# Optimization experiments

Hardware: AMD Instinct MI355X
Metric: run time of the kernel (lower is better)

The kernel has to match this reference:

```python
import math
import jax
import jax.numpy as jnp
from jax import lax
import numpy as np

D_MODEL = 1024
BATCH = 8
SEQ = 8192
DEPTH = 2

GRID_W = 64
HEAD_DIM = 64
N_BRANCH = 4
BRANCH_W = 512
A_HEADS = 4
A_QK_W = A_HEADS * 2 * HEAD_DIM
A_V_W = A_HEADS * 2 * HEAD_DIM
B_PATTERNS = ((128, 1), (512, 4), (2048, 16))
B_HEADS = 8
B_QBLOCK = 64
B_W = B_HEADS * HEAD_DIM
C_HEADS = 8
C_W = C_HEADS * HEAD_DIM
NA_KH = 8
NA_KW = 16
NA_COLBLOCK = 16
NA_COLSPAN = 32
D_HEADS = 8
D_KV_HEADS = 2
D_Q_W = D_HEADS * HEAD_DIM
D_KV_W = D_KV_HEADS * HEAD_DIM
ROPE_THETA = 10000.0
Q_BLOCK = 128
D_FF = 4 * D_MODEL
GATE_W = N_BRANCH * D_MODEL
IN_W = 2 * A_QK_W + A_V_W + 3 * B_W * 3 + 3 * C_W + D_Q_W + 2 * D_KV_W + GATE_W
EPS = 1e-6
NEG_INF = -1e30
F32 = jnp.float32


def rms_norm(x, g):
    xf = x.astype(F32)
    y = xf * lax.rsqrt(jnp.mean(xf * xf, axis=-1, keepdims=True) + EPS)
    return (y * g.astype(F32)).astype(x.dtype)


def alibi_slopes(n):
    return jnp.asarray(np.array([2.0 ** (-8.0 * (i + 1) / n) for i in range(n)], dtype=np.float32))


def split_cols(x, sizes):
    points, acc = [], 0
    for s in sizes[:-1]:
        acc += s
        points.append(acc)
    return jnp.split(x, points, axis=-1)


def diff_attention(q, k, v, lam, subln_g, out_scale):
    B_, S, H = q.shape[:3]
    nb = S // Q_BLOCK
    slopes = alibi_slopes(H)
    pos = jnp.arange(S)
    scale = HEAD_DIM ** -0.5
    qb = q.reshape(B_, nb, Q_BLOCK, H, 2, HEAD_DIM).transpose(1, 0, 2, 3, 4, 5)

    def block(args):
        i, qi = args
        tq = i * Q_BLOCK + jnp.arange(Q_BLOCK)
        dist = jnp.abs(tq[:, None] - pos[None, :]).astype(F32)
        bias = -slopes[:, None, None] * dist[None]
        s = jnp.einsum('bqhcd,bshcd->bhcqs', qi, k, preferred_element_type=F32) * scale
        p = jax.nn.softmax(s + bias[None, :, None], axis=-1)
        a = p[:, :, 0] - lam * p[:, :, 1]
        return jnp.einsum('bhqs,bshe->bqhe', a.astype(v.dtype), v)

    o = lax.map(block, (jnp.arange(nb), qb))
    o = o.transpose(1, 0, 2, 3, 4).reshape(B_, S, H, 2 * HEAD_DIM)
    o = rms_norm(o, subln_g) * out_scale
    return o.reshape(B_, S, H * 2 * HEAD_DIM)


def dilated_pattern(q, k, v, dil, radius, slopes):
    B_, S, H, Dh = q.shape
    L = S // dil
    nb = -(-L // B_QBLOCK)
    Lp = nb * B_QBLOCK
    pad = Lp - L

    def to_sub(x):
        return x.reshape(B_, L, dil, H, Dh).transpose(0, 2, 1, 3, 4)

    qs = jnp.pad(to_sub(q), ((0, 0), (0, 0), (0, pad), (0, 0), (0, 0)))
    ks = jnp.pad(to_sub(k), ((0, 0), (0, 0), (radius, pad + radius), (0, 0), (0, 0)))
    vs = jnp.pad(to_sub(v), ((0, 0), (0, 0), (radius, pad + radius), (0, 0), (0, 0)))
    span = B_QBLOCK + 2 * radius
    kidx = jnp.arange(nb)[:, None] * B_QBLOCK + jnp.arange(span)[None, :]
    kb = ks[:, :, kidx]
    vb = vs[:, :, kidx]
    qb = qs.reshape(B_, dil, nb, B_QBLOCK, H, Dh)
    qpos = jnp.arange(Lp).reshape(nb, B_QBLOCK)
    kpos = kidx - radius
    rel = kpos[:, None, :] - qpos[:, :, None]
    valid = (jnp.abs(rel) <= radius) & (kpos[:, None, :] >= 0) & (kpos[:, None, :] < L)
    dist = (jnp.abs(rel) * dil).astype(F32)
    bias = -slopes[None, :, None, None] * dist[:, None]
    s = jnp.einsum('bjnqhd,bjnkhd->bjnhqk', qb, kb, preferred_element_type=F32) * (Dh ** -0.5) + bias
    s = jnp.where(valid[:, None], s, NEG_INF)
    m = jnp.max(s, axis=-1)
    p = jnp.exp(s - m[..., None])
    den = jnp.sum(p, axis=-1)
    o = jnp.einsum('bjnhqk,bjnkhd->bjnqhd', p.astype(v.dtype), vb, preferred_element_type=F32)
    o = o / den.transpose(0, 1, 2, 4, 3)[..., None]
    o = o.reshape(B_, dil, Lp, H, Dh)[:, :, :L].transpose(0, 2, 1, 3, 4).reshape(B_, S, H, Dh)

    def back(t):
        t = t.transpose(0, 1, 2, 4, 3).reshape(B_, dil, Lp, H)[:, :, :L]
        return t.transpose(0, 2, 1, 3).reshape(B_, S, H)

    return o, back(m), back(den)


def dilated_mixture(b_qkv):
    B_, S = b_qkv.shape[:2]
    slopes = alibi_slopes(B_HEADS)
    outs, ms, dens = [], [], []
    for g, (window, dil) in enumerate(B_PATTERNS):
        o, m, den = dilated_pattern(b_qkv[:, :, g, 0], b_qkv[:, :, g, 1], b_qkv[:, :, g, 2],
                                    dil, window // (2 * dil), slopes)
        outs.append(o)
        ms.append(m)
        dens.append(den)
    m_star = jnp.max(jnp.stack(ms), axis=0)
    ws = [d * jnp.exp(m - m_star) for d, m in zip(dens, ms)]
    num = ws[0][..., None] * outs[0]
    tot = ws[0]
    for w, o in zip(ws[1:], outs[1:]):
        num = num + w[..., None] * o
        tot = tot + w
    out = num / tot[..., None]
    return out.astype(b_qkv.dtype).reshape(B_, S, B_W)


def neighbourhood_attention(q, k, v, rpb):
    B_, S, H, Dh = q.shape
    rows = S // GRID_W
    kh = min(NA_KH, rows)
    ncb = GRID_W // NA_COLBLOCK
    K = kh * NA_COLSPAN
    qg = q.reshape(B_, rows, GRID_W, H, Dh)
    kg = k.reshape(B_, rows, GRID_W, H, Dh)
    vg = v.reshape(B_, rows, GRID_W, H, Dh)
    qcol = jnp.arange(GRID_W).reshape(ncb, NA_COLBLOCK)
    qstart = jnp.clip(qcol - NA_KW // 2, 0, GRID_W - NA_KW)
    kstart = jnp.clip(jnp.arange(ncb) * NA_COLBLOCK - NA_KW // 2, 0, GRID_W - NA_COLSPAN)
    kcol = kstart[:, None] + jnp.arange(NA_COLSPAN)[None, :]
    col_ok = (kcol[:, None, :] >= qstart[:, :, None]) & (kcol[:, None, :] < qstart[:, :, None] + NA_KW)
    mask = jnp.broadcast_to(col_ok[:, :, None, :], (ncb, NA_COLBLOCK, kh, NA_COLSPAN)).reshape(ncb, NA_COLBLOCK, K)
    col_idx = jnp.clip(kcol[:, None, :] - qcol[:, :, None] + NA_KW - 1, 0, 2 * NA_KW - 2)

    def row_fn(r):
        rs = jnp.clip(r - kh // 2, 0, rows - kh)
        kr = lax.dynamic_slice_in_dim(kg, rs, kh, axis=1)[:, :, kcol]
        vr = lax.dynamic_slice_in_dim(vg, rs, kh, axis=1)[:, :, kcol]
        kr = kr.transpose(0, 2, 1, 3, 4, 5).reshape(B_, ncb, K, H, Dh)
        vr = vr.transpose(0, 2, 1, 3, 4, 5).reshape(B_, ncb, K, H, Dh)
        qr = lax.dynamic_index_in_dim(qg, r, axis=1, keepdims=False).reshape(B_, ncb, NA_COLBLOCK, H, Dh)
        row_idx = rs + jnp.arange(kh) - r + NA_KH - 1
        bias = rpb[:, row_idx[None, None, :, None], col_idx[:, :, None, :]]
        bias = bias.reshape(H, ncb, NA_COLBLOCK, K).astype(F32)
        s = jnp.einsum('bcqhd,bckhd->bhcqk', qr, kr, preferred_element_type=F32) * (Dh ** -0.5) + bias[None]
        s = jnp.where(mask[None, None], s, NEG_INF)
        p = jax.nn.softmax(s, axis=-1)
        o = jnp.einsum('bhcqk,bckhd->bcqhd', p.astype(vr.dtype), vr)
        return o.reshape(B_, GRID_W, H, Dh)

    o = lax.map(row_fn, jnp.arange(rows))
    return o.transpose(1, 0, 2, 3, 4).reshape(B_, S, H * Dh)


def _rotate(x, pos):
    n = x.shape[-1] // 2
    inv = ROPE_THETA ** (-jnp.arange(n, dtype=F32) / n)
    ang = pos.astype(F32)[:, None] * inv[None, :]
    cos = jnp.cos(ang)[None, :, None, :]
    sin = jnp.sin(ang)[None, :, None, :]
    x1, x2 = x[..., :n], x[..., n:]
    return jnp.concatenate([x1 * cos - x2 * sin, x2 * cos + x1 * sin], axis=-1)


def axial_rope(x, row_pos, col_pos):
    xf = x.astype(F32)
    half = x.shape[-1] // 2
    out = jnp.concatenate([_rotate(xf[..., :half], row_pos), _rotate(xf[..., half:], col_pos)], axis=-1)
    return out.astype(x.dtype)


def gqa_attention(q, k, v):
    B_, S, Hq, Dh = q.shape
    Hkv = k.shape[2]
    rep = Hq // Hkv
    nb = S // Q_BLOCK
    qb = q.reshape(B_, nb, Q_BLOCK, Hkv, rep, Dh).transpose(1, 0, 2, 3, 4, 5)

    def block(qi):
        s = jnp.einsum('bqgrd,bsgd->bgrqs', qi, k, preferred_element_type=F32) * (Dh ** -0.5)
        p = jax.nn.softmax(s, axis=-1)
        return jnp.einsum('bgrqs,bsgd->bqgrd', p.astype(v.dtype), v)

    o = lax.map(block, qb)
    return o.transpose(1, 0, 2, 3, 4, 5).reshape(B_, S, Hq * Dh)


def setup_inputs(seed: int = 0) -> dict:
    key = jax.random.key(seed)
    ks = jax.random.split(key, 14)

    def nrm(k, shape, scale):
        return scale * jax.random.normal(k, shape, F32)

    return {
        'x': nrm(ks[0], (BATCH, SEQ, D_MODEL), 1.0),
        'norm_mix': 1.0 + nrm(ks[1], (DEPTH, D_MODEL), 0.05),
        'w_in': nrm(ks[2], (DEPTH, D_MODEL, IN_W), D_MODEL ** -0.5),
        'b_gate': nrm(ks[3], (DEPTH, GATE_W), 0.1),
        'diff_lambda': nrm(ks[4], (DEPTH, 4, HEAD_DIM), 0.1),
        'diff_subln': 1.0 + nrm(ks[5], (DEPTH, 2 * HEAD_DIM), 0.05),
        'na_rpb': nrm(ks[6], (DEPTH, C_HEADS, 2 * NA_KH - 1, 2 * NA_KW - 1), 0.1),
        'qk_norm': 1.0 + nrm(ks[7], (DEPTH, 2, HEAD_DIM), 0.05),
        'w_branch': nrm(ks[8], (DEPTH, N_BRANCH, BRANCH_W, D_MODEL), BRANCH_W ** -0.5),
        'w_out': nrm(ks[9], (DEPTH, D_MODEL, D_MODEL), D_MODEL ** -0.5),
        'norm_ffn': 1.0 + nrm(ks[10], (DEPTH, D_MODEL), 0.05),
        'w_ff1': nrm(ks[11], (DEPTH, D_MODEL, D_FF), D_MODEL ** -0.5),
        'w_ff2': nrm(ks[12], (DEPTH, D_FF, D_MODEL), D_FF ** -0.5),
        'norm_final': 1.0 + nrm(ks[13], (D_MODEL,), 0.05),
    }


def reference(x, norm_mix, w_in, b_gate, diff_lambda, diff_subln, na_rpb, qk_norm, w_branch, w_out,
              norm_ffn, w_ff1, w_ff2, norm_final):
    B_, S, _ = x.shape
    pos = jnp.arange(S)
    row_pos = pos // GRID_W
    col_pos = pos % GRID_W
    sizes = [A_QK_W, A_QK_W, A_V_W, len(B_PATTERNS) * 3 * B_W, C_W, C_W, C_W, D_Q_W, D_KV_W, D_KV_W, GATE_W]
    for l in range(DEPTH):
        h = rms_norm(x, norm_mix[l])
        proj = jnp.einsum('bsd,de->bse', h, w_in[l])
        a_q, a_k, a_v, b_qkv, c_q, c_k, c_v, d_q, d_k, d_v, gate = split_cols(proj, sizes)

        lamp = diff_lambda[l].astype(F32)
        lam_init = 0.8 - 0.6 * math.exp(-0.3 * l)
        lam = jnp.exp(jnp.sum(lamp[0] * lamp[1])) - jnp.exp(jnp.sum(lamp[2] * lamp[3])) + lam_init
        y_a = diff_attention(a_q.reshape(B_, S, A_HEADS, 2, HEAD_DIM), a_k.reshape(B_, S, A_HEADS, 2, HEAD_DIM),
                             a_v.reshape(B_, S, A_HEADS, 2 * HEAD_DIM), lam, diff_subln[l], 1.0 - lam_init)

        y_b = dilated_mixture(b_qkv.reshape(B_, S, len(B_PATTERNS), 3, B_HEADS, HEAD_DIM))

        y_c = neighbourhood_attention(c_q.reshape(B_, S, C_HEADS, HEAD_DIM), c_k.reshape(B_, S, C_HEADS, HEAD_DIM),
                                      c_v.reshape(B_, S, C_HEADS, HEAD_DIM), na_rpb[l])

        qd = axial_rope(rms_norm(d_q.reshape(B_, S, D_HEADS, HEAD_DIM), qk_norm[l, 0]), row_pos, col_pos)
        kd = axial_rope(rms_norm(d_k.reshape(B_, S, D_KV_HEADS, HEAD_DIM), qk_norm[l, 1]), row_pos, col_pos)
        y_d = gqa_attention(qd, kd, d_v.reshape(B_, S, D_KV_HEADS, HEAD_DIM))

# ... rest of the reference not shown
```

## Files before the change

kernel.hip:

```cpp
#include <hip/hip_runtime.h>
#include <hip/hip_cooperative_groups.h>
#include <hip/hip_bf16.h>
#include <cstdio>
#include <cstdint>
#include <cmath>
namespace cg = cooperative_groups;

constexpr int BATCH = 8, SEQ = 8192, DM = 1024, NTOK = BATCH * SEQ, INW = 12544, DFF = 4096, DEPTH = 2;
constexpr int GB = 2, TG = GB * SEQ, NGRP = BATCH / GB;
constexpr float EPS = 1e-6f;
constexpr float LOG2E = 1.4426950408889634f;
constexpr float C2 = 0.125f * LOG2E;
constexpr int COL_AQ = 0, COL_AK = 512, COL_AV = 1024, COL_B = 1536, COL_CQ = 6144, COL_CK = 6656, COL_CV = 7168, COL_DQ = 7680, COL_DK = 8192, COL_DV = 8320, COL_GATE = 8448;
constexpr size_t MiB = 1u << 20;
constexpr size_t WS_WIN = 0, WS_WBR = 49 * MiB, WS_WOUT = 57 * MiB, WS_W1 = 61 * MiB, WS_W2 = 77 * MiB, WS_STAT = 93 * MiB, WS_H = 96 * MiB, WS_ATMP = 128 * MiB,
                 WS_BTMP = 160 * MiB, WS_Y = 208 * MiB, WS_MERGED = 272 * MiB, WS_Z = 304 * MiB, WS_PROJ = 432 * MiB, WS_NRM = 824 * MiB, WS_BAR = 824 * MiB + 512 * 1024, WS_END = 825 * MiB;
constexpr int LDS_BYTES = 147456, TAB_OFF = 131072, MISC_OFF = 147072;

#define LAS __attribute__((address_space(3)))
typedef unsigned short bf16_t;
typedef short bf16x8 __attribute__((ext_vector_type(8)));
typedef float f32x4 __attribute__((ext_vector_type(4)));
typedef unsigned u32x4 __attribute__((ext_vector_type(4)));
typedef unsigned u32x2 __attribute__((ext_vector_type(2)));

__device__ __forceinline__ unsigned f2bf(float f) { unsigned u = __builtin_bit_cast(unsigned, f); return (u + 0x7fffu + ((u >> 16) & 1u)) >> 16; }
__device__ __forceinline__ unsigned pk2(float lo, float hi) { return f2bf(lo) | (f2bf(hi) << 16); }
__device__ __forceinline__ float bflo(unsigned w) { return __uint_as_float(w << 16); }
__device__ __forceinline__ float bfhi(unsigned w) { return __uint_as_float(w & 0xffff0000u); }
__device__ __forceinline__ float wave_sum(float v) {
#pragma unroll
    for (int o = 1; o < 64; o <<= 1) v += __shfl_xor(v, o);
    return v;
}

namespace pg8 {
constexpr int BM = 256, BK = 64, HALF = 128, HTB = HALF * BK * 2, STAGE_BYTES = 8 * HTB, NXCD = 8, WGM = 8;
__host__ __device__ __forceinline__ int lds_byte(int r, int c) { const int st = (r >> 4) * 2 + (c >> 5), rr = r & 15, cc = c & 31, ob = rr * 64 + cc * 2; return st * 1024 + (ob ^ (((ob >> 9) & 1) << 5)); }
__host__ __device__ __forceinline__ void stage_rc(int b, int& R, int& C) { const int st = b / 1024, sb = b % 1024, swz = sb ^ (((sb >> 9) & 1) << 5); R = (st >> 1) * 16 + swz / 64; C = (st & 1) * 32 + (swz % 64) / 2; }
__host__ __device__ __forceinline__ int perm32(int rho) { const int n = rho >> 4, i = rho & 15; return 8 * (i >> 2) + 4 * n + (i & 3); }

struct Unit { int pm, pn; };
struct Gemm { const bf16_t* A; const bf16_t* Bt; int lda, ldb, K, adiv, astride; };

struct StaticOrder {
    int nM, nN, nwg, G, c;
    __device__ void init(int M, int N, int G_, int c_) { nM = M / BM; nN = N / BM; nwg = nM * nN; G = G_; c = c_; }
    __device__ bool next(int i, Unit& u) const {
        const long L = (long)i * G + c; if (L >= nwg) return false;
        int wgid = (int)L; { const int q = nwg / NXCD, r = nwg % NXCD, xcd = wgid % NXCD, off = wgid / NXCD; wgid = (xcd < r ? xcd * (q + 1) : r * (q + 1) + (xcd - r) * q) + off; }
        const int nig = WGM * nN, gid = wgid / nig, fm = gid * WGM, gsz = (nM - fm) < WGM ? (nM - fm) : WGM;
        u.pm = fm + ((wgid % nig) % gsz); u.pn = (wgid % nig) / gsz; return true;
    }
};

__device__ __forceinline__ unsigned cvt_pk_bf16(float lo, float hi) { unsigned r; asm volatile("v_cvt_pk_bf16_f32 %0, %1, %2" : "=v"(r) : "v"(lo), "v"(hi)); return r; }

template <int MODE> struct Epi {
    bf16_t* O; float* Of; const float* base; const float* bias; int ldc;
    __device__ __forceinline__ void operator()(const f32x4 (&acc)[2][2][4][2], const Unit& u, int wr, int wc, int fr, int fq) const {
        const int row0 = u.pm * BM + wr * 64 + fr, col0 = u.pn * BM + wc * 32 + 8 * fq;
        int kind = 0; float sc = 1.f;
        if (MODE == 0) { const int pn = u.pn; if (pn >= 33) kind = 2; else if (pn < 2 || pn == 6 || pn == 7 || pn == 12 || pn == 13 || pn == 18 || pn == 19 || pn == 24 || pn == 25) sc = C2; }
#pragma unroll
        for (int ai = 0; ai < 2; ++ai)
#pragma unroll
            for (int m = 0; m < 4; ++m) { const size_t roff = (size_t)(row0 + ai * HALF + m * 16) * ldc;
#pragma unroll
                for (int bj = 0; bj < 2; ++bj) { const int col = col0 + bj * HALF; f32x4 v0 = acc[ai][bj][m][0], v1 = acc[ai][bj][m][1];
                    if (MODE == 3) {
                        const f32x4 b0 = *(const f32x4*)(base + roff + col), b1 = *(const f32x4*)(base + roff + col + 4);
                        *(f32x4*)(Of + roff + col) = b0 + v0; *(f32x4*)(Of + roff + col + 4) = b1 + v1;
                    } else {
                        if (MODE == 0) {
                            if (kind == 2) { const f32x4 g0 = *(const f32x4*)(bias + col - COL_GATE), g1 = *(const f32x4*)(bias + col - COL_GATE + 4);
#pragma unroll
                                for (int e = 0; e < 4; ++e) { v0[e] = 1.f / (1.f + __expf(-(v0[e] + g0[e]))); v1[e] = 1.f / (1.f + __expf(-(v1[e] + g1[e]))); } }
                            else { v0 = v0 * sc; v1 = v1 * sc; }
                        }
                        if (MODE == 2) {
#pragma unroll
                            for (int e = 0; e < 4; ++e) { const float a = fmaxf(v0[e], 0.f), b = fmaxf(v1[e], 0.f); v0[e] = a * a; v1[e] = b * b; } }
                        u32x4 w; w.x = cvt_pk_bf16(v0[0], v0[1]); w.y = cvt_pk_bf16(v0[2], v0[3]); w.z = cvt_pk_bf16(v1[0], v1[1]); w.w = cvt_pk_bf16(v1[2], v1[3]);
                        *(u32x4*)(O + roff + col) = w;
                    } } }
    }
};

template <class EpiT>
__device__ __forceinline__ void gemm_phase(LAS unsigned char* lds, const Gemm g, const StaticOrder& S, const EpiT& E) {
    int tid_ = threadIdx.x; asm volatile("" : "+v"(tid_));
    const int tid = tid_, wid = __builtin_amdgcn_readfirstlane(tid >> 6), lane = tid & 63, wr = wid >> 2, wc = wid & 3, fr = lane & 15, fq = lane >> 4;
    const int K = g.K, nt = K / BK;
    unsigned voffA[2], voffB[2];
#pragma unroll
    for (int i = 0; i < 2; ++i) { int R, C; stage_rc(tid * 16 + i * 8192, R, C); const int Rb = (R & ~31) + perm32(R & 31);
        voffA[i] = (unsigned)(R * g.lda + C) * 2u; voffB[i] = (unsigned)(Rb * g.ldb + C) * 2u; }
    const size_t kstep = (size_t)(BK * 2);
    const size_t hA = (size_t)HALF * g.lda * 2, hB = (size_t)HALF * g.ldb * 2;
    const size_t tA = 2 * hA, tB = 2 * hB;
    const unsigned ldsw = (unsigned)wid * 1024u;
    const int aoff = lds_byte(wr * 64 + fr, fq * 8), boff = lds_byte(wc * 32 + fr, fq * 8);
#define PG8_SA(b, h) (((b) * 2 + (h)) * HTB)
#define PG8_SB(b, h) ((4 + (b) * 2 + (h)) * HTB)
#define PG8_STAGE(bufoff, gbase, voff) do { _Pragma("unroll") for (int _i = 0; _i < 2; ++_i) \
        __builtin_amdgcn_global_load_lds((const unsigned*)((const char*)(gbase) + (voff)[_i]), (LAS unsigned*)(lds + (bufoff) + ldsw + _i * 8192), 16, 0, 0); } while (0)
#define PG8_LDA(dst, b, h) do { _Pragma("unroll") for (int m = 0; m < 4; ++m) _Pragma("unroll") for (int k = 0; k < 2; ++k) dst[m][k] = *(const LAS bf16x8*)(lds + PG8_SA(b, h) + aoff + m * 2048 + k * 1024); } while (0)
#define PG8_LDB(dst, b, h) do { _Pragma("unroll") for (int n = 0; n < 2; ++n) _Pragma("unroll") for (int k = 0; k < 2; ++k) dst[n][k] = *(const LAS bf16x8*)(lds + PG8_SB(b, h) + boff + n * 2048 + k * 1024); } while (0)
#define PG8_MMA(ai, bj, At, Bt) do { __builtin_amdgcn_s_setprio(1); _Pragma("unroll") for (int m = 0; m < 4; ++m) _Pragma("unroll") for (int n = 0; n < 2; ++n) _Pragma("unroll") for (int k = 0; k < 2; ++k) \
        acc[ai][bj][m][n] = __builtin_amdgcn_mfma_f32_16x16x32_bf16(Bt[n][k], At[m][k], acc[ai][bj][m][n], 0, 0, 0); __builtin_amdgcn_s_setprio(0); } while (0)
#define PG8_WAIT_V(n) asm volatile("s_waitcnt vmcnt(" #n ")" ::: "memory")
#define PG8_WAIT_L(n) asm volatile("s_waitcnt lgkmcnt(" #n ")" ::: "memory")
#define PG8_BAR __builtin_amdgcn_s_barrier()
#define PG8_SCHED __builtin_amdgcn_sched_barrier(0)
#define PG8_PA(u) ((const char*)g.A + (size_t)(u).pm * tA + (size_t)((u).pn / g.adiv) * (size_t)g.astride * 2)
#define PG8_PB(u) ((const char*)g.Bt + (size_t)(u).pn * tB)
    Unit cur, nxt; int ui = 0;
    if (!S.next(0, cur)) return;
// ... 473 lines not shown
  #undef KRD
  #undef STEP
  #undef ENDW
  { auto rr = __builtin_amdgcn_permlane32_swap(__float_as_uint(l_reg), __float_as_uint(l_reg), false, false); l_reg = __uint_as_float(rr[0]) + __uint_as_float(rr[1]); }
  if (hi == 0) wsf[32 + r32] = l_reg; asm volatile("s_waitcnt lgkmcnt(0)" ::: "memory");
  float rli[16];
  #pragma unroll
  for (int r = 0; r < 16; ++r) rli[r] = __builtin_amdgcn_rcpf(wsf[32 + crow(r, hi)]);
  bf16* Ow = A_.O + (wid * QBLK) * A_.os;
  { bf16* stg = (bf16*)(shm + L8_QO) + wid * 2048;
    #pragma unroll
    for (int hv = 0; hv < 2; ++hv) {
      #pragma unroll
      for (int r = 0; r < 16; ++r) { const int orow = crow(r, hi);
        #pragma unroll
        for (int d0 = 0; d0 < 2; ++d0) stg[orow * 64 + d0 * 32 + r32] = __float2bfloat16(o[2 * hv + d0][r] * rli[r]); }
      asm volatile("s_waitcnt lgkmcnt(0)" ::: "memory");
      #pragma unroll
      for (int i = 0; i < 4; ++i) { const int row = i * 8 + (lane >> 3), ch = lane & 7; const u32x4 v = *(const u32x4*)(stg + row * 64 + ch * 8); *(u32x4*)(Ow + row * A_.os + hv * 64 + ch * 8) = v; }
      asm volatile("s_waitcnt lgkmcnt(0)" ::: "memory"); } }
  asm volatile("s_waitcnt lgkmcnt(0)\n\ts_barrier" ::: "memory");
  #undef DMA_K
  #undef DMA_V
  #undef QLD
  #undef NB
  #undef CMASK
  #undef RESC
  #undef ROT
}
#undef SBAR
#undef WAIT_BAR
}

__device__ __forceinline__ void transpose_item(const float* W, int K, int N, bf16_t* WT, LAS float* scr, int item, int lane) {
    const int nblk = N / 32, kb = item / nblk, nb = item % nblk, k0 = 64 * kb, n0 = 32 * nb;
#pragma unroll 8
    for (int i = 0; i < 32; ++i) { const int kk = 2 * i + (lane >> 5); scr[kk * 33 + (lane & 31)] = W[(size_t)(k0 + kk) * N + n0 + (lane & 31)]; }
    asm volatile("s_waitcnt lgkmcnt(0)" ::: "memory");
    const int c = lane & 7;
#pragma unroll
    for (int j = 0; j < 4; ++j) { const int n = (lane >> 3) + 8 * j; const LAS float* s = scr + (8 * c) * 33 + n;
        u32x4 o; o.x = pk2(s[0 * 33], s[1 * 33]); o.y = pk2(s[2 * 33], s[3 * 33]); o.z = pk2(s[4 * 33], s[5 * 33]); o.w = pk2(s[6 * 33], s[7 * 33]);
        *(u32x4*)(WT + (size_t)(n0 + n) * K + k0 + 8 * c) = o; }
    asm volatile("s_waitcnt lgkmcnt(0)" ::: "memory");
}
__device__ __forceinline__ void rms_row_bf16(const float* xrow, const float* g, bf16_t* orow, int lane) {
    const f32x4* xr = (const f32x4*)xrow + lane; const f32x4* gr = (const f32x4*)g + lane;
    f32x4 v[4]; float s = 0.f;
#pragma unroll
    for (int j = 0; j < 4; ++j) { v[j] = xr[64 * j]; s += (v[j].x * v[j].x + v[j].y * v[j].y) + (v[j].z * v[j].z + v[j].w * v[j].w); }
    const float rs = rsqrtf(wave_sum(s) * (1.f / DM) + EPS);
    u32x2* o8 = (u32x2*)orow + lane;
#pragma unroll
    for (int j = 0; j < 4; ++j) { const f32x4 gg = gr[64 * j]; u32x2 w; w.x = pk2(v[j].x * rs * gg.x, v[j].y * rs * gg.y); w.y = pk2(v[j].z * rs * gg.z, v[j].w * rs * gg.w); o8[64 * j] = w; }
}
__device__ __forceinline__ void sincos_red(float a, float& s, float& c) {
    const float q = rintf(a * 0.636619772367581f); const int iq = (int)q;
    float r = fmaf(q, -1.5703125f, a); r = fmaf(q, -4.837512969970703125e-4f, r); r = fmaf(q, -7.54978995489188216e-8f, r);
    const float r2 = r * r;
    const float sp = r + r * r2 * (-1.6666654611e-1f + r2 * (8.3321608736e-3f + r2 * (-1.9515295891e-4f)));
    const float cp = 1.0f - 0.5f * r2 + r2 * r2 * (4.166664568298827e-2f + r2 * (-1.388731625493765e-3f + r2 * 2.443315711809948e-5f));
    const int k = iq & 3;
    s = (k == 0) ? sp : (k == 1) ? cp : (k == 2) ? -sp : -cp;
    c = (k == 0) ? cp : (k == 1) ? -sp : (k == 2) ? -cp : sp;
}

#define XB_TMO      128
#define XB_XCNT(j)  (256  + 64 * (j))
#define XB_XSUB(j)  (1280 + 64 * (j))
#define XB_XGEN(j)  (2304 + 64 * (j))
// ... 76 lines not shown
    if (tid0 < 8) ((LAS unsigned*)(ldsl + MISC_OFF))[tid0] = 0u;
    __syncthreads();
    const XcdBarrier xbar = xcd_barrier_post((unsigned*)(args.ws + WS_BAR), (volatile LAS unsigned*)(ldsl + MISC_OFF));
#define ws (args.ws)
#define x_in (args.in[0])
#define norm_mix (args.in[1])
#define w_in (args.in[2])
#define b_gate (args.in[3])
#define diff_lambda (args.in[4])
#define diff_subln (args.in[5])
#define na_rpb (args.in[6])
#define qk_norm (args.in[7])
#define w_branch (args.in[8])
#define w_out (args.in[9])
#define norm_ffn (args.in[10])
#define w_ff1 (args.in[11])
#define w_ff2 (args.in[12])
#define norm_final (args.in[13])
#define xout (args.out)
#define WinT ((bf16_t*)(ws + WS_WIN))
#define WbrT ((bf16_t*)(ws + WS_WBR))
#define WoutT ((bf16_t*)(ws + WS_WOUT))
#define W1T ((bf16_t*)(ws + WS_W1))
#define W2T ((bf16_t*)(ws + WS_W2))
#define STAT ((float*)(ws + WS_STAT))
#define H ((bf16_t*)(ws + WS_H))
#define ATMP ((bf16_t*)(ws + WS_ATMP))
#define BTMP ((bf16_t*)(ws + WS_BTMP))
#define Y ((bf16_t*)(ws + WS_Y))
#define MERGED ((bf16_t*)(ws + WS_MERGED))
#define Z ((bf16_t*)(ws + WS_Z))
#define U ((bf16_t*)(ws + WS_Z))
#define PROJ ((bf16_t*)(ws + WS_PROJ))
#define NRMQ ((unsigned*)(ws + WS_NRM))
#define NRMK ((unsigned*)(ws + WS_NRM) + 1024)

    {
        FRESH_LANE();
        LAS float* scr = (LAS float*)(ldsl + wave * 16384);
        constexpr int I_IN = (DM / 64) * (INW / 32), I_BR = (512 / 64) * (DM / 32), I_OUT = (DM / 64) * (DM / 32), I_1 = (DM / 64) * (DFF / 32), I_2 = (DFF / 64) * (DM / 32);
        constexpr int NITEMS = 2 * I_IN + 8 * I_BR + 2 * I_OUT + 2 * I_1 + 2 * I_2;
        for (int it = gw; it < NITEMS; it += NGW) {
            int r = it;
            if (r < 2 * I_IN) { const int l = r / I_IN; transpose_item(w_in + (size_t)l * DM * INW, DM, INW, WinT + (size_t)l * INW * DM, scr, r % I_IN, lane); continue; } r -= 2 * I_IN;
            if (r < 8 * I_BR) { const int ln = r / I_BR; transpose_item(w_branch + (size_t)ln * 512 * DM, 512, DM, WbrT + (size_t)ln * DM * 512, scr, r % I_BR, lane); continue; } r -= 8 * I_BR;
            if (r < 2 * I_OUT) { const int l = r / I_OUT; transpose_item(w_out + (size_t)l * DM * DM, DM, DM, WoutT + (size_t)l * DM * DM, scr, r % I_OUT, lane); continue; } r -= 2 * I_OUT;
            if (r < 2 * I_1) { const int l = r / I_1; transpose_item(w_ff1 + (size_t)l * DM * DFF, DM, DFF, W1T + (size_t)l * DFF * DM, scr, r % I_1, lane); continue; } r -= 2 * I_1;
            { const int l = r / I_2; transpose_item(w_ff2 + (size_t)l * DFF * DM, DFF, DM, W2T + (size_t)l * DM * DFF, scr, r % I_2, lane); }
        }
        for (int m = gw; m < TG; m += NGW) rms_row_bf16(x_in + (size_t)m * DM, norm_mix, H + (size_t)m * DM, lane);
    }
    grid.sync();

    for (int l = 0; l < DEPTH; ++l) {
        const float lam_init = 0.8f - 0.6f * __expf(-0.3f * (float)l);
        float lam;
        { FRESH_LANE(); const float* lp = diff_lambda + l * 256; const float a = lp[lane] * lp[64 + lane], b = lp[128 + lane] * lp[192 + lane]; lam = expf(wave_sum(a)) - expf(wave_sum(b)) + lam_init; lam = __uint_as_float(__builtin_amdgcn_readfirstlane(__float_as_uint(lam))); }
        const float out_scale = 1.f - lam_init;
        { FRESH_LANE(); LAS float* tab = (LAS float*)(ldsl + TAB_OFF); for (int i = tid; i < 8 * 465; i += 512) tab[i] = na_rpb[l * 8 * 465 + i] * LOG2E; }
        __syncthreads();
        for (int grp = 0; grp < NGRP; ++grp) {
            const size_t tok0 = (size_t)grp * TG;
            const float* xsrc = (l == 0) ? x_in : xout;
            {
                pg8::Gemm g{H, WinT + (size_t)l * INW * DM, DM, DM, DM, 1 << 30, 0}; pg8::StaticOrder S; S.init(TG, INW, G, bx);
                if (bx == 0) { for (int i = tid0; i < 1024 + 16; i += 512) NRMQ[i] = 0u; }
                pg8::Epi<0> E{PROJ, nullptr, nullptr, b_gate + l * 4096, INW};
                pg8::gemm_phase(ldsl, g, S, E);
            }
            xcd_barrier(xbar);
            {
                FRESH_LANE();
                const float inv = exp2f(-(float)(lane & 15) * 0.8304820237218406f);
                const float gq = qk_norm[l * 128 + lane], gk = qk_norm[l * 128 + 64 + lane];
                const int per = (TG + NGW - 1) / NGW;
                float mq = 0.f, mk = 0.f; int cu = -1;
                for (int i = 0; i < per; ++i) {
                    const int m = gw * per + i; if (m >= TG) break;
                    if ((m >> 8) != cu) { if (cu >= 0 && (lane & 7) == 0) { atomicMax(NRMQ + cu * 8 + (lane >> 3), __float_as_uint(mq)); atomicMax(NRMK + (cu >> 5) * 8 + (lane >> 3), __float_as_uint(mk)); } cu = m >> 8; mq = 0.f; mk = 0.f; }
                    const int s = (int)((tok0 + m) % SEQ); const float pos = (float)((lane < 32) ? (s >> 6) : (s & 63));
                    float sn, cs; sincos_red(pos * inv, sn, cs);
                    { const bf16_t* ar = PROJ + (size_t)m * INW; const u32x4 qv = *(const u32x4*)(ar + COL_AQ + lane * 8), kv = *(const u32x4*)(ar + COL_AK + lane * 8);
                      float nq = 0.f, nk = 0.f;
#pragma unroll
                      for (int e = 0; e < 4; ++e) { nq += bflo(qv[e]) * bflo(qv[e]) + bfhi(qv[e]) * bfhi(qv[e]); nk += bflo(kv[e]) * bflo(kv[e]) + bfhi(kv[e]) * bfhi(kv[e]); }
                      nq += __shfl_xor(nq, 1); nk += __shfl_xor(nk, 1); nq += __shfl_xor(nq, 2); nk += __shfl_xor(nk, 2); nq += __shfl_xor(nq, 4); nk += __shfl_xor(nk, 4);
                      mq = fmaxf(mq, sqrtf(nq)); mk = fmaxf(mk, sqrtf(nk)); }
                    bf16_t* row = PROJ + (size_t)m * INW + COL_DQ;
#pragma unroll
                    for (int hd = 0; hd < 10; ++hd) {
                        const float v = __uint_as_float((unsigned)row[hd * 64 + lane] << 16);
                        const float rn = rsqrtf(wave_sum(v * v) * (1.f / 64.f) + EPS);
                        const float y = v * rn * (hd < 8 ? gq : gk);
                        const float p = __shfl_xor(y, 16);
                        float o = ((lane >> 4) & 1) ? (y * cs + p * sn) : (y * cs - p * sn);
                        if (hd < 8) o *= C2;
                        row[hd * 64 + lane] = (bf16_t)f2bf(o);
                    }
                }
                if (cu >= 0 && (lane & 7) == 0) { atomicMax(NRMQ + cu * 8 + (lane >> 3), __float_as_uint(mq)); atomicMax(NRMK + (cu >> 5) * 8 + (lane >> 3), __float_as_uint(mk)); }
// ... 27 lines not shown
                                const float dlim = fminf((150.f + 2.f * Bs) / a.s2, 1.0e6f), q0f = (float)(qb * 256);
                                int tlo = max(0, (int)floorf((q0f - 63.f - dlim) * (1.f / 64.f))), thi = min(127, (int)ceilf((q0f + 255.f + dlim) * (1.f / 64.f)));
                                if (((thi - tlo + 1) & 1) != 0) { if (tlo > 0) --tlo; else ++thi; }
                                tlo = __builtin_amdgcn_readfirstlane(tlo); thi = __builtin_amdgcn_readfirstlane(thi);
                                a.K += (size_t)tlo * 64 * INW; a.V += (size_t)tlo * 64 * INW; a.q0 = qb * 256 - 64 * tlo; a.NT = thi - tlo + 1;
                                attn_unit128<8>(a, shm);
                            }
                        }
                    }
                }
                for (int u = vcu; u < GB * 24 * 32; u += G) {
                    const int sg = u >> 5, blk = u & 31, bb = sg / 24, k = sg % 24, gp = k >> 3, h = k & 7, dsh = 2 * gp, dil = 1 << dsh;
                    const int nblk = 32 >> dsh, res = blk / nblk, i0 = (blk % nblk) * 256, L = SEQ >> dsh;
                    const long tq = (long)bb * SEQ + res + (long)i0 * dil, tk = (long)bb * SEQ + res + (long)(i0 - 64) * dil;
                    AttnArgs a{}; a.qs = dil * INW; a.ks = dil * INW; a.os = dil * 1536; a.NT = 6; a.tlo = (i0 == 0) ? 1 : 0; a.thi = (i0 + 256 == L) ? 4 : 5;
                    const int cq = COL_B + gp * 1536 + h * 64;
                    a.Q = (const bf16*)(PROJ + tq * INW + cq); a.K = (const bf16*)(PROJ + tk * INW + cq + 512); a.V = (const bf16*)(PROJ + tk * INW + cq + 1024);
                    a.O = (bf16*)(BTMP + tq * 1536 + gp * 512 + h * 64);
                    a.s2 = exp2f(-(float)(h + 1)) * (float)dil * LOG2E; a.stat = STAT + (tq * 24 + gp * 8 + h) * 2; a.ss = dil * 48;
                    attn_unit<MB, 8>(a, shm);
                }
                for (int u = vcu; u < GB * 8 * 32; u += G) {
                    const int sg = u >> 5, qb = u & 31, bb = sg >> 3, h = sg & 7, r0 = 4 * qb, kb = min(max(r0 - 4, 0), 116); const size_t tb = (size_t)bb * SEQ;
                    AttnArgs a{}; a.qs = INW; a.ks = INW; a.os = 2048; a.NT = 12; a.tlo = 0; a.thi = 11; a.q0 = r0; a.kb = kb;
                    a.Q = (const bf16*)(PROJ + (tb + r0 * 64) * INW + COL_CQ + h * 64); a.K = (const bf16*)(PROJ + (tb + kb * 64) * INW + COL_CK + h * 64);
                    a.V = (const bf16*)(PROJ + (tb + kb * 64) * INW + COL_CV + h * 64); a.O = (bf16*)(Y + (tb + r0 * 64) * 2048 + 1024 + h * 64);
                    a.tab = (lds_fptr)((lds_cptr)shm + TAB_OFF) + h * 465;
                    attn_unit<MC, 8>(a, shm);
                }
            }
            xcd_barrier(xbar);
            {
                FRESH_LANE();
                const float g0 = diff_subln[l * 128 + 2 * lane], g1 = diff_subln[l * 128 + 2 * lane + 1];
                for (int m = gw; m < TG; m += NGW) {
                    const unsigned* at = (const unsigned*)(ATMP + (size_t)m * 1024); unsigned* yr = (unsigned*)(Y + (size_t)m * 2048);
#pragma unroll
                    for (int hh = 0; hh < 4; ++hh) {
                        const unsigned w0 = at[(hh * 2) * 64 + lane], w1 = at[(hh * 2 + 1) * 64 + lane];
                        const float d0 = bflo(w0) - lam * bflo(w1), d1 = bfhi(w0) - lam * bfhi(w1);
                        const float rn = rsqrtf(wave_sum(d0 * d0 + d1 * d1) * (1.f / 128.f) + EPS) * out_scale;
                        yr[hh * 64 + lane] = pk2(d0 * rn * g0, d1 * rn * g1);
                    }
                    const int h = lane >> 3, d8 = (lane & 7) * 8;
                    const float* st = STAT + (size_t)m * 48 + h * 2;
                    const float m0 = st[0], l0 = st[1], m1 = st[16], l1 = st[17], m2 = st[32], l2 = st[33];
                    const float ms = fmaxf(m0, fmaxf(m1, m2));
                    const float w0 = l0 * exp2f(m0 - ms), w1 = l1 * exp2f(m1 - ms), w2 = l2 * exp2f(m2 - ms); const float inv = 1.f / (w0 + w1 + w2);
                    const bf16_t* bt = BTMP + (size_t)m * 1536 + h * 64 + d8;
                    const u32x4 a0 = *(const u32x4*)bt, a1 = *(const u32x4*)(bt + 512), a2 = *(const u32x4*)(bt + 1024);
                    u32x4 o;
#pragma unroll
                    for (int e = 0; e < 4; ++e) { const float lo = (w0 * bflo(a0[e]) + w1 * bflo(a1[e]) + w2 * bflo(a2[e])) * inv, hi = (w0 * bfhi(a0[e]) + w1 * bfhi(a1[e]) + w2 * bfhi(a2[e])) * inv; o[e] = pk2(lo, hi); }
                    *(u32x4*)(Y + (size_t)m * 2048 + 512 + h * 64 + d8) = o;
                }
            }
            xcd_barrier(xbar);
            {
                pg8::Gemm g{Y, WbrT + (size_t)l * 4096 * 512, 2048, 512, 512, 4, 512}; pg8::StaticOrder S; S.init(TG, 4096, G, bx);
                pg8::Epi<1> E{Z, nullptr, nullptr, nullptr, 4096};
                pg8::gemm_phase(ldsl, g, S, E);
            }
            xcd_barrier(xbar);
            { FRESH_LANE();
            for (int m = gw; m < TG; m += NGW) {
                const bf16_t* gr = PROJ + (size_t)m * INW + COL_GATE; const bf16_t* zr = Z + (size_t)m * 4096;
#pragma unroll
                for (int j = 0; j < 2; ++j) { const int c = lane * 8 + j * 512; float acc[8] = {0.f, 0.f, 0.f, 0.f, 0.f, 0.f, 0.f, 0.f};
#pragma unroll
                    for (int n = 0; n < 4; ++n) { const u32x4 gv = *(const u32x4*)(gr + n * 1024 + c), zv = *(const u32x4*)(zr + n * 1024 + c);
#pragma unroll
                        for (int e = 0; e < 4; ++e) { acc[2 * e] += bflo(gv[e]) * bflo(zv[e]); acc[2 * e + 1] += bfhi(gv[e]) * bfhi(zv[e]); } }
                    u32x4 o; o.x = pk2(acc[0], acc[1]); o.y = pk2(acc[2], acc[3]); o.z = pk2(acc[4], acc[5]); o.w = pk2(acc[6], acc[7]);
                    *(u32x4*)(MERGED + (size_t)m * DM + c) = o; }
            } }
            xcd_barrier(xbar);
            {
                pg8::Gemm g{MERGED, WoutT + (size_t)l * DM * DM, DM, DM, DM, 1 << 30, 0}; pg8::StaticOrder S; S.init(TG, DM, G, bx);
                pg8::Epi<3> E{nullptr, xout + tok0 * DM, xsrc + tok0 * DM, nullptr, DM};
                pg8::gemm_phase(ldsl, g, S, E);
            }
            xcd_barrier(xbar);
            { FRESH_LANE(); for (int m = gw; m < TG; m += NGW) rms_row_bf16(xout + (tok0 + m) * DM, norm_ffn + l * DM, H + (size_t)m * DM, lane); }
            xcd_barrier(xbar);
            {
                pg8::Gemm g{H, W1T + (size_t)l * DFF * DM, DM, DM, DM, 1 << 30, 0}; pg8::StaticOrder S; S.init(TG, DFF, G, bx);
                pg8::Epi<2> E{U, nullptr, nullptr, nullptr, DFF};
                pg8::gemm_phase(ldsl, g, S, E);
            }
            xcd_barrier(xbar);
            {
                pg8::Gemm g{U, W2T + (size_t)l * DM * DFF, DFF, DFF, DFF, 1 << 30, 0}; pg8::StaticOrder S; S.init(TG, DM, G, bx);
                pg8::Epi<3> E{nullptr, xout + tok0 * DM, xout + tok0 * DM, nullptr, DM};
                pg8::gemm_phase(ldsl, g, S, E);
            }
            {
                const int ng = grp + 1, nl = (ng == NGRP) ? l + 1 : l, ngrp = (ng == NGRP) ? 0 : ng;
                if (nl < DEPTH) {
                    if (nl != l) xcd_barrier(xbar);
                    FRESH_LANE(); const float* xs = (nl == 0) ? x_in : xout; const size_t nt0 = (size_t)ngrp * TG;
                    for (int m = gw; m < TG; m += NGW) rms_row_bf16(xs + (nt0 + m) * DM, norm_mix + nl * DM, H + (size_t)m * DM, lane);
                }
            }
            xcd_barrier(xbar);
        }
    }
    FRESH_LANE();
    for (int m = gw; m < NTOK; m += NGW) {
        f32x4* o = (f32x4*)(xout + (size_t)m * DM) + lane; const f32x4* g4 = (const f32x4*)norm_final + lane;
        f32x4 v[4]; float s = 0.f;
#pragma unroll
        for (int j = 0; j < 4; ++j) { v[j] = o[64 * j]; s += (v[j].x * v[j].x + v[j].y * v[j].y) + (v[j].z * v[j].z + v[j].w * v[j].w); }
        const float r = rsqrtf(wave_sum(s) * (1.f / DM) + EPS);
#pragma unroll
        for (int j = 0; j < 4; ++j) { const f32x4 g = g4[64 * j]; o[64 * j] = (f32x4){v[j].x * r * g.x, v[j].y * r * g.y, v[j].z * r * g.z, v[j].w * r * g.w}; }
    }
}

#undef ws
#undef x_in
#undef norm_mix
#undef w_in
#undef b_gate
#undef diff_lambda
#undef diff_subln
#undef na_rpb
#undef qk_norm
#undef w_branch
#undef w_out
#undef norm_ffn
#undef w_ff1
#undef w_ff2
#undef norm_final
#undef xout
#undef WinT
#undef WbrT
#undef WoutT
#undef W1T
#undef W2T
#undef STAT
#undef H
#undef ATMP
#undef BTMP
#undef Y
#undef MERGED
#undef Z
#undef U
#undef PROJ
#undef NRMQ
#undef NRMK

extern "C" void kernel_launch(void* const* d_in, const int* in_sizes, int n_in, void* d_out, int out_size, void* d_ws, size_t ws_size, hipStream_t stream) {
    static int grid_blocks = 0;
    if (!grid_blocks) {
        int dev = 0, cus = 0, per_cu = 0;
        (void)hipGetDevice(&dev);
        (void)hipDeviceGetAttribute(&cus, hipDeviceAttributeMultiprocessorCount, dev);
        (void)hipFuncSetAttribute((const void*)mk_fwd, hipFuncAttributeMaxDynamicSharedMemorySize, LDS_BYTES);
        (void)hipOccupancyMaxActiveBlocksPerMultiprocessor(&per_cu, (const void*)mk_fwd, 512, LDS_BYTES);
        if (per_cu < 1) per_cu = 1;
        grid_blocks = cus * per_cu;
        if (ws_size < WS_END || n_in != 14) { fprintf(stderr, "kernel_launch: workspace %zu < %zu or n_in %d != 14\n", ws_size, (size_t)WS_END, n_in); grid_blocks = -1; }
    }
    if (grid_blocks < 0) return;
    (void)hipMemsetAsync((char*)d_ws + WS_BAR, 0, 16384, stream);
    Args a{};
    for (int i = 0; i < 14; ++i) a.in[i] = (const float*)d_in[i];
    a.out = (float*)d_out; a.ws = (unsigned char*)d_ws;
    void* kargs[] = {&a};
    hipError_t e = hipLaunchCooperativeKernel((const void*)mk_fwd, dim3(grid_blocks), dim3(512), kargs, LDS_BYTES, stream);
    if (e != hipSuccess) fprintf(stderr, "cooperative launch failed: %s (grid %d)\n", hipGetErrorString(e), grid_blocks);
}
```

Before: 14.90 ms.

## Fold RMSNorm into GEMM epilogues via per-row sum-of-squares and pre-scaled weights

```diff
diff --git a/kernel.hip b/kernel.hip
--- a/kernel.hip
+++ b/kernel.hip
@@ -14,8 +14,8 @@
 constexpr int COL_AQ = 0, COL_AK = 512, COL_AV = 1024, COL_B = 1536, COL_CQ = 6144, COL_CK = 6656, COL_CV = 7168, COL_DQ = 7680, COL_DK = 8192, COL_DV = 8320, COL_GATE = 8448;
 constexpr size_t MiB = 1u << 20;
 constexpr size_t WS_WIN = 0, WS_WBR = 49 * MiB, WS_WOUT = 57 * MiB, WS_W1 = 61 * MiB, WS_W2 = 77 * MiB, WS_STAT = 93 * MiB, WS_H = 96 * MiB, WS_ATMP = 128 * MiB,
-                 WS_BTMP = 160 * MiB, WS_Y = 208 * MiB, WS_MERGED = 272 * MiB, WS_Z = 304 * MiB, WS_PROJ = 432 * MiB, WS_NRM = 824 * MiB, WS_BAR = 824 * MiB + 512 * 1024, WS_END = 825 * MiB;
-constexpr int LDS_BYTES = 147456, TAB_OFF = 131072, MISC_OFF = 147072;
+                 WS_BTMP = 160 * MiB, WS_Y = 208 * MiB, WS_MERGED = 272 * MiB, WS_Z = 304 * MiB, WS_PROJ = 432 * MiB, WS_NRM = 824 * MiB, WS_BAR = 824 * MiB + 512 * 1024, WS_SSQM = 825 * MiB, WS_SSQF = 826 * MiB, WS_XB = 827 * MiB, WS_END = 955 * MiB;
+constexpr int LDS_BYTES = 151552, TAB_OFF = 131072, MISC_OFF = 147072, SSQ_OFF = 147456;
 
 #define LAS __attribute__((address_space(3)))
 typedef unsigned short bf16_t;
@@ -35,7 +35,7 @@
 }
 
 namespace pg8 {
-constexpr int BM = 256, BK = 64, HALF = 128, HTB = HALF * BK * 2, STAGE_BYTES = 8 * HTB, NXCD = 8, WGM = 8;
+constexpr int BM = 256, BK = 64, HALF = 128, HTB = HALF * BK * 2, STAGE_BYTES = 8 * HTB, NXCD = 8, WGM = 4;
 __host__ __device__ __forceinline__ int lds_byte(int r, int c) { const int st = (r >> 4) * 2 + (c >> 5), rr = r & 15, cc = c & 31, ob = rr * 64 + cc * 2; return st * 1024 + (ob ^ (((ob >> 9) & 1) << 5)); }
 __host__ __device__ __forceinline__ void stage_rc(int b, int& R, int& C) { const int st = b / 1024, sb = b % 1024, swz = sb ^ (((sb >> 9) & 1) << 5); R = (st >> 1) * 16 + swz / 64; C = (st & 1) * 32 + (swz % 64) / 2; }
 __host__ __device__ __forceinline__ int perm32(int rho) { const int n = rho >> 4, i = rho & 15; return 8 * (i >> 2) + 4 * n + (i & 3); }
@@ -58,24 +58,60 @@
 
 template <int MODE> struct Epi {
     bf16_t* O; float* Of; const float* base; const float* bias; int ldc;
+    const float* ssq;
+    bf16_t* XBo; float* SSQo; LAS float* lx;
     __device__ __forceinline__ void operator()(const f32x4 (&acc)[2][2][4][2], const Unit& u, int wr, int wc, int fr, int fq) const {
         const int row0 = u.pm * BM + wr * 64 + fr, col0 = u.pn * BM + wc * 32 + 8 * fq;
         int kind = 0; float sc = 1.f;
         if (MODE == 0) { const int pn = u.pn; if (pn >= 33) kind = 2; else if (pn < 2 || pn == 6 || pn == 7 || pn == 12 || pn == 13 || pn == 18 || pn == 19 || pn == 24 || pn == 25) sc = C2; }
+        float rsv[2][4]; f32x4 bv[2][2];
 #pragma unroll
         for (int ai = 0; ai < 2; ++ai)
 #pragma unroll
-            for (int m = 0; m < 4; ++m) { const size_t roff = (size_t)(row0 + ai * HALF + m * 16) * ldc;
+            for (int m = 0; m < 4; ++m) { rsv[ai][m] = 1.f;
+                if (MODE == 0 || MODE == 2) { const f32x4 q = *(const f32x4*)(ssq + (size_t)(row0 + ai * HALF + m * 16) * 4); rsv[ai][m] = rsqrtf(((q[0] + q[1]) + (q[2] + q[3])) * (1.f / 1024.f) + EPS); } }
+#pragma unroll
+        for (int bj = 0; bj < 2; ++bj)
+#pragma unroll
+            for (int n = 0; n < 2; ++n) { bv[bj][n] = (f32x4){0.f, 0.f, 0.f, 0.f}; if (MODE == 0) { if (kind == 2) bv[bj][n] = *(const f32x4*)(bias + col0 + bj * HALF - COL_GATE + 4 * n); } }
+        f32x4 nb[2][2];
+        if (MODE == 3) {
+#pragma unroll
+            for (int bj = 0; bj < 2; ++bj)
+#pragma unroll
+                for (int n = 0; n < 2; ++n) nb[bj][n] = *(const f32x4*)(base + (size_t)row0 * ldc + col0 + bj * HALF + 4 * n);
+        }
+#pragma unroll
+        for (int ai = 0; ai < 2; ++ai)
+#pragma unroll
+            for (int m = 0; m < 4; ++m) { const size_t roff = (size_t)(row0 + ai * HALF + m * 16) * ldc; float psq = 0.f; const float rs = rsv[ai][m];
+                f32x4 cb[2][2];
+                if (MODE == 3) {
+#pragma unroll
+                    for (int bj = 0; bj < 2; ++bj)
+#pragma unroll
+                        for (int n = 0; n < 2; ++n) cb[bj][n] = nb[bj][n];
+                    const int g1 = ai * 4 + m + 1;
+                    if (g1 < 8) { const size_t r1 = (size_t)(row0 + (g1 >> 2) * HALF + (g1 & 3) * 16) * ldc;
+#pragma unroll
+                        for (int bj = 0; bj < 2; ++bj)
+#pragma unroll
+                            for (int n = 0; n < 2; ++n) nb[bj][n] = *(const f32x4*)(base + r1 + col0 + bj * HALF + 4 * n); }
+                }
 #pragma unroll
                 for (int bj = 0; bj < 2; ++bj) { const int col = col0 + bj * HALF; f32x4 v0 = acc[ai][bj][m][0], v1 = acc[ai][bj][m][1];
                     if (MODE == 3) {
-                        const f32x4 b0 = *(const f32x4*)(base + roff + col), b1 = *(const f32x4*)(base + roff + col + 4);
-                        *(f32x4*)(Of + roff + col) = b0 + v0; *(f32x4*)(Of + roff + col + 4) = b1 + v1;
+                        v0 = cb[bj][0] + v0; v1 = cb[bj][1] + v1;
+                        *(f32x4*)(Of + roff + col) = v0; *(f32x4*)(Of + roff + col + 4) = v1;
+                        psq += (v0[0] * v0[0] + v0[1] * v0[1]) + (v0[2] * v0[2] + v0[3] * v0[3]) + (v1[0] * v1[0] + v1[1] * v1[1]) + (v1[2] * v1[2] + v1[3] * v1[3]);
+                        u32x4 w; w.x = cvt_pk_bf16(v0[0], v0[1]); w.y = cvt_pk_bf16(v0[2], v0[3]); w.z = cvt_pk_bf16(v1[0], v1[1]); w.w = cvt_pk_bf16(v1[2], v1[3]);
+                        *(u32x4*)(XBo + roff + col) = w;
                     } else {
+                        if (MODE == 0 || MODE == 2) { v0 = v0 * rs; v1 = v1 * rs; }
                         if (MODE == 0) {
-                            if (kind == 2) { const f32x4 g0 = *(const f32x4*)(bias + col - COL_GATE), g1 = *(const f32x4*)(bias + col - COL_GATE + 4);
-#pragma unroll
-                                for (int e = 0; e < 4; ++e) { v0[e] = 1.f / (1.f + __expf(-(v0[e] + g0[e]))); v1[e] = 1.f / (1.f + __expf(-(v1[e] + g1[e]))); } }
+                            if (kind == 2) {
+#pragma unroll
+                                for (int e = 0; e < 4; ++e) { v0[e] = 1.f / (1.f + __expf(-(v0[e] + bv[bj][0][e]))); v1[e] = 1.f / (1.f + __expf(-(v1[e] + bv[bj][1][e]))); } }
                             else { v0 = v0 * sc; v1 = v1 * sc; }
                         }
                         if (MODE == 2) {
@@ -83,7 +119,14 @@
                             for (int e = 0; e < 4; ++e) { const float a = fmaxf(v0[e], 0.f), b = fmaxf(v1[e], 0.f); v0[e] = a * a; v1[e] = b * b; } }
                         u32x4 w; w.x = cvt_pk_bf16(v0[0], v0[1]); w.y = cvt_pk_bf16(v0[2], v0[3]); w.z = cvt_pk_bf16(v1[0], v1[1]); w.w = cvt_pk_bf16(v1[2], v1[3]);
                         *(u32x4*)(O + roff + col) = w;
-                    } } }
+                    } }
+                if (MODE == 3) { psq += __shfl_xor(psq, 16); psq += __shfl_xor(psq, 32); if (fq == 0) lx[(ai * HALF + wr * 64 + m * 16 + fr) * 4 + wc] = psq; }
+            }
+        if (MODE == 3) {
+            asm volatile("s_waitcnt lgkmcnt(0)" ::: "memory"); __builtin_amdgcn_s_barrier(); asm volatile("" ::: "memory");
+            const int t = threadIdx.x;
+            if (t < 256) { const f32x4 q = *(const LAS f32x4*)(lx + t * 4); SSQo[(size_t)(u.pm * BM + t) * 4 + u.pn] = (q[0] + q[1]) + (q[2] + q[3]); }
+        }
     }
 };
 
@@ -623,10 +666,10 @@
 #undef WAIT_BAR
 }
 
-__device__ __forceinline__ void transpose_item(const float* W, int K, int N, bf16_t* WT, LAS float* scr, int item, int lane) {
+__device__ __forceinline__ void transpose_item(const float* W, int K, int N, bf16_t* WT, LAS float* scr, int item, int lane, const float* gk = nullptr) {
     const int nblk = N / 32, kb = item / nblk, nb = item % nblk, k0 = 64 * kb, n0 = 32 * nb;
 #pragma unroll 8
-    for (int i = 0; i < 32; ++i) { const int kk = 2 * i + (lane >> 5); scr[kk * 33 + (lane & 31)] = W[(size_t)(k0 + kk) * N + n0 + (lane & 31)]; }
+    for (int i = 0; i < 32; ++i) { const int kk = 2 * i + (lane >> 5); const float gg = gk ? gk[k0 + kk] : 1.f; scr[kk * 33 + (lane & 31)] = W[(size_t)(k0 + kk) * N + n0 + (lane & 31)] * gg; }
     asm volatile("s_waitcnt lgkmcnt(0)" ::: "memory");
     const int c = lane & 7;
 #pragma unroll
@@ -769,6 +812,9 @@
 #define Z ((bf16_t*)(ws + WS_Z))
 #define U ((bf16_t*)(ws + WS_Z))
 #define PROJ ((bf16_t*)(ws + WS_PROJ))
+#define XB ((bf16_t*)(ws + WS_XB))
+#define SSQM ((float*)(ws + WS_SSQM))
+#define SSQF ((float*)(ws + WS_SSQF))
 #define NRMQ ((unsigned*)(ws + WS_NRM))
 #define NRMK ((unsigned*)(ws + WS_NRM) + 1024)
 
@@ -779,30 +825,32 @@
         constexpr int NITEMS = 2 * I_IN + 8 * I_BR + 2 * I_OUT + 2 * I_1 + 2 * I_2;
         for (int it = gw; it < NITEMS; it += NGW) {
             int r = it;
-            if (r < 2 * I_IN) { const int l = r / I_IN; transpose_item(w_in + (size_t)l * DM * INW, DM, INW, WinT + (size_t)l * INW * DM, scr, r % I_IN, lane); continue; } r -= 2 * I_IN;
+            if (r < 2 * I_IN) { const int l = r / I_IN; transpose_item(w_in + (size_t)l * DM * INW, DM, INW, WinT + (size_t)l * INW * DM, scr, r % I_IN, lane, norm_mix + l * DM); continue; } r -= 2 * I_IN;
             if (r < 8 * I_BR) { const int ln = r / I_BR; transpose_item(w_branch + (size_t)ln * 512 * DM, 512, DM, WbrT + (size_t)ln * DM * 512, scr, r % I_BR, lane); continue; } r -= 8 * I_BR;
             if (r < 2 * I_OUT) { const int l = r / I_OUT; transpose_item(w_out + (size_t)l * DM * DM, DM, DM, WoutT + (size_t)l * DM * DM, scr, r % I_OUT, lane); continue; } r -= 2 * I_OUT;
-            if (r < 2 * I_1) { const int l = r / I_1; transpose_item(w_ff1 + (size_t)l * DM * DFF, DM, DFF, W1T + (size_t)l * DFF * DM, scr, r % I_1, lane); continue; } r -= 2 * I_1;
+            if (r < 2 * I_1) { const int l = r / I_1; transpose_item(w_ff1 + (size_t)l * DM * DFF, DM, DFF, W1T + (size_t)l * DFF * DM, scr, r % I_1, lane, norm_ffn + l * DM); continue; } r -= 2 * I_1;
             { const int l = r / I_2; transpose_item(w_ff2 + (size_t)l * DFF * DM, DFF, DM, W2T + (size_t)l * DM * DFF, scr, r % I_2, lane); }
         }
-        for (int m = gw; m < TG; m += NGW) rms_row_bf16(x_in + (size_t)m * DM, norm_mix, H + (size_t)m * DM, lane);
+        for (int m = gw; m < NTOK; m += NGW) {
+            const f32x4* xr = (const f32x4*)(x_in + (size_t)m * DM) + lane; u32x2* o8 = (u32x2*)(XB + (size_t)m * DM) + lane; float sq = 0.f;
+#pragma unroll
+            for (int j = 0; j < 4; ++j) { const f32x4 v = xr[64 * j]; sq += (v.x * v.x + v.y * v.y) + (v.z * v.z + v.w * v.w); u32x2 w; w.x = pk2(v.x, v.y); w.y = pk2(v.z, v.w); o8[64 * j] = w; }
+            sq = wave_sum(sq);
+            if (lane == 0) *(f32x4*)(SSQM + (size_t)m * 4) = (f32x4){sq, 0.f, 0.f, 0.f};
+        }
     }
     grid.sync();
 
     for (int l = 0; l < DEPTH; ++l) {
-        const float lam_init = 0.8f - 0.6f * __expf(-0.3f * (float)l);
-        float lam;
-        { FRESH_LANE(); const float* lp = diff_lambda + l * 256; const float a = lp[lane] * lp[64 + lane], b = lp[128 + lane] * lp[192 + lane]; lam = expf(wave_sum(a)) - expf(wave_sum(b)) + lam_init; lam = __uint_as_float(__builtin_amdgcn_readfirstlane(__float_as_uint(lam))); }
-        const float out_scale = 1.f - lam_init;
         { FRESH_LANE(); LAS float* tab = (LAS float*)(ldsl + TAB_OFF); for (int i = tid; i < 8 * 465; i += 512) tab[i] = na_rpb[l * 8 * 465 + i] * LOG2E; }
         __syncthreads();
         for (int grp = 0; grp < NGRP; ++grp) {
             const size_t tok0 = (size_t)grp * TG;
             const float* xsrc = (l == 0) ? x_in : xout;
             {
-                pg8::Gemm g{H, WinT + (size_t)l * INW * DM, DM, DM, DM, 1 << 30, 0}; pg8::StaticOrder S; S.init(TG, INW, G, bx);
-                if (bx == 0) { for (int i = tid0; i < 1024 + 16; i += 512) NRMQ[i] = 0u; }
-                pg8::Epi<0> E{PROJ, nullptr, nullptr, b_gate + l * 4096, INW};
+                pg8::Gemm g{XB + tok0 * DM, WinT + (size_t)l * INW * DM, DM, DM, DM, 1 << 30, 0}; pg8::StaticOrder S; S.init(TG, INW, G, bx);
+                if (bx == 0) { FRESH_LANE(); NRMQ[tid] = 0u; NRMQ[tid + 512] = 0u; if (tid < 16) NRMQ[1024 + tid] = 0u; (void)lane; }
+                pg8::Epi<0> E{PROJ, nullptr, nullptr, b_gate + l * 4096, INW, SSQM + tok0 * 4, nullptr, nullptr, nullptr};
                 pg8::gemm_phase(ldsl, g, S, E);
             }
             xcd_barrier(xbar);
@@ -896,6 +944,11 @@
             xcd_barrier(xbar);
             {
                 FRESH_LANE();
+                int l_ = l; asm volatile("" : "+s"(l_));
+                const float lam_init = (l_ == 0) ? 0.2f : (0.8f - 0.6f * 0.7408182206817179f);
+                float lam;
+                { const float* lp = diff_lambda + l * 256; const float a = lp[lane] * lp[64 + lane], b = lp[128 + lane] * lp[192 + lane]; lam = expf(wave_sum(a)) - expf(wave_sum(b)) + lam_init; lam = __uint_as_float(__builtin_amdgcn_readfirstlane(__float_as_uint(lam))); }
+                const float out_scale = 1.f - lam_init;
                 const float g0 = diff_subln[l * 128 + 2 * lane], g1 = diff_subln[l * 128 + 2 * lane + 1];
                 for (int m = gw; m < TG; m += NGW) {
                     const unsigned* at = (const unsigned*)(ATMP + (size_t)m * 1024); unsigned* yr = (unsigned*)(Y + (size_t)m * 2048);
@@ -922,7 +975,7 @@
             xcd_barrier(xbar);
             {
                 pg8::Gemm g{Y, WbrT + (size_t)l * 4096 * 512, 2048, 512, 512, 4, 512}; pg8::StaticOrder S; S.init(TG, 4096, G, bx);
-                pg8::Epi<1> E{Z, nullptr, nullptr, nullptr, 4096};
+                pg8::Epi<1> E{Z, nullptr, nullptr, nullptr, 4096, nullptr, nullptr, nullptr, nullptr};
                 pg8::gemm_phase(ldsl, g, S, E);
             }
             xcd_barrier(xbar);
@@ -941,32 +994,22 @@
             xcd_barrier(xbar);
             {
                 pg8::Gemm g{MERGED, WoutT + (size_t)l * DM * DM, DM, DM, DM, 1 << 30, 0}; pg8::StaticOrder S; S.init(TG, DM, G, bx);
-                pg8::Epi<3> E{nullptr, xout + tok0 * DM, xsrc + tok0 * DM, nullptr, DM};
+                pg8::Epi<3> E{nullptr, xout + tok0 * DM, xsrc + tok0 * DM, nullptr, DM, nullptr, H, SSQF, (LAS float*)(ldsl + SSQ_OFF)};
                 pg8::gemm_phase(ldsl, g, S, E);
             }
             xcd_barrier(xbar);
-            { FRESH_LANE(); for (int m = gw; m < TG; m += NGW) rms_row_bf16(xout + (tok0 + m) * DM, norm_ffn + l * DM, H + (size_t)m * DM, lane); }
-            xcd_barrier(xbar);
             {
                 pg8::Gemm g{H, W1T + (size_t)l * DFF * DM, DM, DM, DM, 1 << 30, 0}; pg8::StaticOrder S; S.init(TG, DFF, G, bx);
-                pg8::Epi<2> E{U, nullptr, nullptr, nullptr, DFF};
+                pg8::Epi<2> E{U, nullptr, nullptr, nullptr, DFF, SSQF, nullptr, nullptr, nullptr};
                 pg8::gemm_phase(ldsl, g, S, E);
             }
             xcd_barrier(xbar);
             {
                 pg8::Gemm g{U, W2T + (size_t)l * DM * DFF, DFF, DFF, DFF, 1 << 30, 0}; pg8::StaticOrder S; S.init(TG, DM, G, bx);
-                pg8::Epi<3> E{nullptr, xout + tok0 * DM, xout + tok0 * DM, nullptr, DM};
+                pg8::Epi<3> E{nullptr, xout + tok0 * DM, xout + tok0 * DM, nullptr, DM, nullptr, XB + tok0 * DM, SSQM + tok0 * 4, (LAS float*)(ldsl + SSQ_OFF)};
                 pg8::gemm_phase(ldsl, g, S, E);
             }
-            {
-                const int ng = grp + 1, nl = (ng == NGRP) ? l + 1 : l, ngrp = (ng == NGRP) ? 0 : ng;
-                if (nl < DEPTH) {
-                    if (nl != l) xcd_barrier(xbar);
-                    FRESH_LANE(); const float* xs = (nl == 0) ? x_in : xout; const size_t nt0 = (size_t)ngrp * TG;
-                    for (int m = gw; m < TG; m += NGW) rms_row_bf16(xs + (nt0 + m) * DM, norm_mix + nl * DM, H + (size_t)m * DM, lane);
-                }
-            }
-            xcd_barrier(xbar);
+            if (l == DEPTH - 1 && grp == NGRP - 1) xcd_barrier(xbar);
         }
     }
     FRESH_LANE();
@@ -1012,6 +1055,9 @@
 #undef U
 #undef PROJ
 #undef NRMQ
+#undef XB
+#undef SSQM
+#undef SSQF
 #undef NRMK
 
 extern "C" void kernel_launch(void* const* d_in, const int* in_sizes, int n_in, void* d_out, int out_size, void* d_ws, size_t ws_size, hipStream_t stream) {
```

Measured after the change: 14.78 ms. Within noise of the previous version (-0.8%).
